# Performance work log

Hardware: AMD Instinct MI355X
Metric: run time of the kernel (lower is better)

The kernel has to match this reference:

```python
"""One inference step of a hybrid decoder layer stack (Hymba-style parallel head groups).

Each layer: sandwich RMSNorm around a parallel token mixer and around a squared-ReLU MLP.
The token mixer is ONE combined input projection whose columns are partitioned into
  [q | k | v] for stick-breaking attention (N_HEADS heads of HEAD_DIM, learned per-head logit bias)
  [x_lru | gate] for a Griffin recurrent branch (width-4 causal depthwise conv -> RG-LRU, times GeLU(gate)).
Group outputs are concatenated and mapped by ONE output projection.
16 learned meta tokens are prepended to prompt sequences (positions 0..15) and dropped from y_prompt.

Inputs:
  x_prompt   (BATCH, SEQ, D_MODEL)
  x_sample   (DEC_BATCH, DEC_SEQ, D_MODEL)
  cache_k    (DEPTH, N_POOL, PAGE_SIZE, N_HEADS, HEAD_DIM)  paged stick-breaking keys
  cache_v    (DEPTH, N_POOL, PAGE_SIZE, N_HEADS, HEAD_DIM)  paged stick-breaking values
  state_h    (DEPTH, DEC_BATCH, LRU_WIDTH)                  RG-LRU hidden state
  state_conv (DEPTH, DEC_BATCH, CONV_WIDTH-1, LRU_WIDTH)    last conv inputs
  page_table (DEC_BATCH, N_PAGES) int32, N_PAGES = PAST_LEN // PAGE_SIZE
  weights (see setup_inputs)

Returns the tuple
  (y_prompt   (BATCH, SEQ, D_MODEL),
   y_sample   (DEC_BATCH, DEC_SEQ, D_MODEL),
   k_prompt   (DEPTH, BATCH, SEQ+N_META, N_HEADS, HEAD_DIM),
   v_prompt   (DEPTH, BATCH, SEQ+N_META, N_HEADS, HEAD_DIM),
   h_prompt   (DEPTH, BATCH, LRU_WIDTH),
   conv_prompt(DEPTH, BATCH, CONV_WIDTH-1, LRU_WIDTH),
   k_sample   (DEPTH, DEC_BATCH, DEC_SEQ, N_HEADS, HEAD_DIM),
   v_sample   (DEPTH, DEC_BATCH, DEC_SEQ, N_HEADS, HEAD_DIM),
   h_sample   (DEPTH, DEC_BATCH, LRU_WIDTH),
   conv_sample(DEPTH, DEC_BATCH, CONV_WIDTH-1, LRU_WIDTH))
"""
import functools
import jax, jax.numpy as jnp
from jax import lax


D_MODEL = 1024
BATCH = 2
SEQ = 8192
DEPTH = 1
DEC_BATCH = 128
DEC_SEQ = 8
PAST_LEN = 2048
PAGE_SIZE = 128

N_META = 16
MIX_WIDTH = D_MODEL
ATTN_WIDTH = MIX_WIDTH // 2
LRU_WIDTH = MIX_WIDTH - ATTN_WIDTH
HEAD_DIM = 64
N_HEADS = ATTN_WIDTH // HEAD_DIM
LRU_BLOCKS = 8
LRU_BLOCK_W = LRU_WIDTH // LRU_BLOCKS
LRU_C = 8.0
CONV_WIDTH = 4
D_FF = 4 * D_MODEL
Q_BLOCK = 128
RMS_EPS = 1e-6
SB_BIAS_INIT = -6.0


def rmsnorm(x, g):
    xf = x.astype(jnp.float32)
    y = xf * lax.rsqrt(jnp.mean(xf * xf, axis=-1, keepdims=True) + RMS_EPS) * g.astype(jnp.float32)
    return y.astype(x.dtype)


def sb_attend(q, q_pos, k, v, k_pos, bias):
    z = jnp.einsum('bqhd,bkhd->bhqk', q.astype(jnp.float32), k.astype(jnp.float32)) * (HEAD_DIM ** -0.5)
    z = z + bias.astype(jnp.float32)[None, :, None, None]
    mask = k_pos[None, :] < q_pos[:, None]
    log_keep = jnp.where(mask, jax.nn.log_sigmoid(-z), 0.0)
    suffix = lax.cumsum(log_keep, axis=3, reverse=True) - log_keep
    w = jnp.where(mask, jnp.exp(jax.nn.log_sigmoid(z) + suffix), 0.0)
    return jnp.einsum('bhqk,bkhd->bqhd', w, v.astype(jnp.float32)).astype(v.dtype)


def sb_prompt(q, k, v, bias):
    B, T = q.shape[0], q.shape[1]
    pos = jnp.arange(T)
    out_meta = sb_attend(q[:, :N_META], pos[:N_META], k, v, pos, bias)
    n_blk = (T - N_META) // Q_BLOCK
    qr = q[:, N_META:].reshape(B, n_blk, Q_BLOCK, N_HEADS, HEAD_DIM).swapaxes(0, 1)
    pr = pos[N_META:].reshape(n_blk, Q_BLOCK)
    out = lax.map(lambda a: sb_attend(a[0], a[1], k, v, pos, bias), (qr, pr))
    out = out.swapaxes(0, 1).reshape(B, T - N_META, N_HEADS, HEAD_DIM)
    return jnp.concatenate([out_meta, out], axis=1)


def sb_sample(q, k, v, bias, cache_k, cache_v, page_table):
    Bd, Tn = q.shape[0], q.shape[1]
    past = page_table.shape[1] * cache_k.shape[1]
    k_past = cache_k[page_table].reshape(Bd, past, N_HEADS, HEAD_DIM).astype(k.dtype)
    v_past = cache_v[page_table].reshape(Bd, past, N_HEADS, HEAD_DIM).astype(v.dtype)
    k_all = jnp.concatenate([k_past, k], axis=1)
    v_all = jnp.concatenate([v_past, v], axis=1)
    pos = jnp.arange(past + Tn)
    return sb_attend(q, pos[past:], k_all, v_all, pos, bias)


def rglru_branch(xl, conv_prev, h_prev, conv_w, conv_b, w_gate_a, b_gate_a, w_gate_x, b_gate_x, lru_lambda):
    B, T, W = xl.shape
    xpad = jnp.concatenate([conv_prev.astype(xl.dtype), xl], axis=1)
    xc = conv_b
    for j in range(CONV_WIDTH):
        xc = xc + xpad[:, j:j + T] * conv_w[j]
    conv_last = xpad[:, -(CONV_WIDTH - 1):]
    xb = xc.reshape(B, T, LRU_BLOCKS, LRU_BLOCK_W)
    r = jax.nn.sigmoid(jnp.einsum('btnc,ncd->btnd', xb, w_gate_a).reshape(B, T, W) + b_gate_a)
    i = jax.nn.sigmoid(jnp.einsum('btnc,ncd->btnd', xb, w_gate_x).reshape(B, T, W) + b_gate_x)
    log_a = -LRU_C * jax.nn.softplus(-lru_lambda.astype(jnp.float32)) * r.astype(jnp.float32)
    a = jnp.exp(log_a)
    b = jnp.sqrt(-jnp.expm1(2.0 * log_a)) * (i * xc).astype(jnp.float32)

    def step(h, ab):
        h = ab[0] * h + ab[1]
        return h, h

    h_last, hs = lax.scan(step, h_prev.astype(jnp.float32), (a.swapaxes(0, 1), b.swapaxes(0, 1)))
    return hs.swapaxes(0, 1).astype(xl.dtype), h_last, conv_last


def layer(x, attend, conv_prev, h_prev, g_mix_pre, g_mix_post, g_mlp_pre, g_mlp_post, w_in,
          conv_w, conv_b, w_gate_a, b_gate_a, w_gate_x, b_gate_x, lru_lambda, w_out, w_up, w_down):
    B, T, _ = x.shape
    hn = rmsnorm(x, g_mix_pre)
    proj = hn @ w_in
    q, k, v, xl, gate = jnp.split(
        proj, [ATTN_WIDTH, 2 * ATTN_WIDTH, 3 * ATTN_WIDTH, 3 * ATTN_WIDTH + LRU_WIDTH], axis=-1)
    q = q.reshape(B, T, N_HEADS, HEAD_DIM)
    k = k.reshape(B, T, N_HEADS, HEAD_DIM)
    v = v.reshape(B, T, N_HEADS, HEAD_DIM)
    attn = attend(q, k, v)
    lru, h_last, conv_last = rglru_branch(xl, conv_prev, h_prev, conv_w, conv_b,
                                          w_gate_a, b_gate_a, w_gate_x, b_gate_x, lru_lambda)
    mixed = jnp.concatenate([attn.reshape(B, T, ATTN_WIDTH), lru * jax.nn.gelu(gate)], axis=-1) @ w_out
    x = x + rmsnorm(mixed, g_mix_post)
    u = jax.nn.relu(rmsnorm(x, g_mlp_pre) @ w_up)
    x = x + rmsnorm((u * u) @ w_down, g_mlp_post)
    return x, k, v, h_last, conv_last


def setup_inputs(seed: int = 0) -> dict:
    key = jax.random.key(seed)
    ks = jax.random.split(key, 24)
    n_pages = PAST_LEN // PAGE_SIZE
    n_pool = (DEC_BATCH * n_pages * 5) // 4
    f32 = jnp.float32
    nrm = lambda k, s, sc: jax.random.normal(k, s, f32) * sc
    page_table = jax.random.permutation(ks[0], n_pool)[:DEC_BATCH * n_pages].reshape(DEC_BATCH, n_pages).astype(jnp.int32)
    u = jax.random.uniform(ks[1], (DEPTH, LRU_WIDTH), f32, 0.9, 0.999)
    s = u ** (1.0 / LRU_C)
    lru_lambda = jnp.log(s) - jnp.log1p(-s)
    return {
        'x_prompt': nrm(ks[2], (BATCH, SEQ, D_MODEL), 1.0),
        'x_sample': nrm(ks[3], (DEC_BATCH, DEC_SEQ, D_MODEL), 1.0),
        'cache_k': nrm(ks[4], (DEPTH, n_pool, PAGE_SIZE, N_HEADS, HEAD_DIM), 1.0),
        'cache_v': nrm(ks[5], (DEPTH, n_pool, PAGE_SIZE, N_HEADS, HEAD_DIM), 1.0),
        'state_h': nrm(ks[6], (DEPTH, DEC_BATCH, LRU_WIDTH), 0.5),
        'state_conv': nrm(ks[7], (DEPTH, DEC_BATCH, CONV_WIDTH - 1, LRU_WIDTH), 1.0),
        'page_table': page_table,
        'meta_tokens': nrm(ks[8], (N_META, D_MODEL), 1.0),
        'g_mix_pre': 1.0 + nrm(ks[9], (DEPTH, D_MODEL), 0.05),
        'g_mix_post': 1.0 + nrm(ks[10], (DEPTH, D_MODEL), 0.05),
        'g_mlp_pre': 1.0 + nrm(ks[11], (DEPTH, D_MODEL), 0.05),
        'g_mlp_post': 1.0 + nrm(ks[12], (DEPTH, D_MODEL), 0.05),
        'w_in': nrm(ks[13], (DEPTH, D_MODEL, 3 * ATTN_WIDTH + 2 * LRU_WIDTH), D_MODEL ** -0.5),
        'sb_bias': SB_BIAS_INIT + nrm(ks[23], (DEPTH, N_HEADS), 0.1),
        'conv_w': nrm(ks[14], (DEPTH, CONV_WIDTH, LRU_WIDTH), CONV_WIDTH ** -0.5),
        'conv_b': nrm(ks[15], (DEPTH, LRU_WIDTH), 0.01),
        'w_gate_a': nrm(ks[16], (DEPTH, LRU_BLOCKS, LRU_BLOCK_W, LRU_BLOCK_W), LRU_BLOCK_W ** -0.5),
        'b_gate_a': nrm(ks[17], (DEPTH, LRU_WIDTH), 0.1),
        'w_gate_x': nrm(ks[18], (DEPTH, LRU_BLOCKS, LRU_BLOCK_W, LRU_BLOCK_W), LRU_BLOCK_W ** -0.5),
        'b_gate_x': nrm(ks[19], (DEPTH, LRU_WIDTH), 0.1),
        'lru_lambda': lru_lambda,
        'w_out': nrm(ks[20], (DEPTH, MIX_WIDTH, D_MODEL), MIX_WIDTH ** -0.5),
        'w_up': nrm(ks[21], (DEPTH, D_MODEL, D_FF), D_MODEL ** -0.5),
        'w_down': nrm(ks[22], (DEPTH, D_FF, D_MODEL), D_FF ** -0.5),
    }


def reference(x_prompt, x_sample, cache_k, cache_v, state_h, state_conv, page_table, meta_tokens,
              g_mix_pre, g_mix_post, g_mlp_pre, g_mlp_post, w_in, sb_bias, conv_w, conv_b, w_gate_a, b_gate_a,
              w_gate_x, b_gate_x, lru_lambda, w_out, w_up, w_down):
    B = x_prompt.shape[0]
    meta = jnp.broadcast_to(meta_tokens.astype(x_prompt.dtype)[None], (B, N_META, D_MODEL))
    xp = jnp.concatenate([meta, x_prompt], axis=1)
    xs = x_sample
    kp_l, vp_l, hp_l, cp_l, ks_l, vs_l, hs_l, cs_l = [], [], [], [], [], [], [], []
    for l in range(DEPTH):
        lw = (g_mix_pre[l], g_mix_post[l], g_mlp_pre[l], g_mlp_post[l], w_in[l], conv_w[l], conv_b[l],
              w_gate_a[l], b_gate_a[l], w_gate_x[l], b_gate_x[l], lru_lambda[l], w_out[l], w_up[l], w_down[l])
        conv0 = jnp.zeros((B, CONV_WIDTH - 1, LRU_WIDTH), xp.dtype)
        h0 = jnp.zeros((B, LRU_WIDTH), jnp.float32)
        attend_p = functools.partial(sb_prompt, bias=sb_bias[l])
        xp, kp, vp, hp, cp = layer(xp, attend_p, conv0, h0, *lw)
        attend_s = functools.partial(sb_sample, bias=sb_bias[l], cache_k=cache_k[l], cache_v=cache_v[l],
                                     page_table=page_table)
        xs, kn, vn, hn, cn = layer(xs, attend_s, state_conv[l], state_h[l], *lw)
        kp_l.append(kp); vp_l.append(vp); hp_l.append(hp); cp_l.append(cp)
        ks_l.append(kn); vs_l.append(vn); hs_l.append(hn); cs_l.append(cn)
    y_prompt = xp[:, N_META:]
    y_sample = xs
    k_prompt = jnp.stack(kp_l, 0)
    v_prompt = jnp.stack(vp_l, 0)
    h_prompt = jnp.stack(hp_l, 0)
    conv_prompt = jnp.stack(cp_l, 0)
    k_sample = jnp.stack(ks_l, 0)
    v_sample = jnp.stack(vs_l, 0)
    h_sample = jnp.stack(hs_l, 0)
    conv_sample = jnp.stack(cs_l, 0)
    return (y_prompt, y_sample, k_prompt, v_prompt, h_prompt, conv_prompt, k_sample, v_sample, h_sample, conv_sample)
```

## Files before the change

### kernel.hip

```cpp
#include <hip/hip_runtime.h>
#include <cstdio>
#include <cstdint>
namespace pg8 {
#define PG8_LAS __attribute__((address_space(3)))
typedef unsigned short bf16_t;
typedef short bf16x8 __attribute__((ext_vector_type(8)));
typedef float f32x4 __attribute__((ext_vector_type(4)));
typedef unsigned u32x4 __attribute__((ext_vector_type(4)));
constexpr int BM = 256, BK = 64, HALF = 128, HTB = HALF * BK * 2  , STAGE_BYTES = 8 * HTB, NXCD = 8, WGM = 8;

__host__ __device__ __forceinline__ int lds_byte(int r, int c) { const int st = (r >> 4) * 2 + (c >> 5), rr = r & 15, cc = c & 31, ob = rr * 64 + cc * 2; return st * 1024 + (ob ^ (((ob >> 9) & 1) << 5)); }
__host__ __device__ __forceinline__ void stage_rc(int b, int& R, int& C) { const int st = b / 1024, sb = b % 1024, swz = sb ^ (((sb >> 9) & 1) << 5); R = (st >> 1) * 16 + swz / 64; C = (st & 1) * 32 + (swz % 64) / 2; }
__host__ __device__ __forceinline__ int perm32(int rho) { const int n = rho >> 4, i = rho & 15; return 8 * (i >> 2) + 4 * n + (i & 3); }

struct Unit { int pm, pn, kb, nk, part; };
struct Gemm { const bf16_t* A; const bf16_t* Bt; int M, N, K; };

struct StaticOrder {
    int nM, nN, nwg, G, c, nkp, lim;
    __host__ __device__ void init(int M, int N, int K, int G_, int c_) { nM = M / BM; nN = N / BM; nwg = nM * nN; G = G_; c = c_; nkp = K / (2 * BK); lim = nwg; }
    __host__ __device__ void unit_of(int L, Unit& u) const {
        int wgid = L; { const int q = nwg / NXCD, r = nwg % NXCD, xcd = wgid % NXCD, off = wgid / NXCD; wgid = (xcd < r ? xcd * (q + 1) : r * (q + 1) + (xcd - r) * q) + off; }
        const int nig = WGM * nN, gid = wgid / nig, fm = gid * WGM, gsz = (nM - fm) < WGM ? (nM - fm) : WGM;
        u.pm = fm + ((wgid % nig) % gsz); u.pn = (wgid % nig) / gsz; u.kb = 0; u.nk = nkp; u.part = 0;
// ... 404 lines not shown
constexpr size_t WS_MIX = 158 * MiB;
constexpr size_t WS_MIXED = 194 * MiB;
constexpr size_t WS_X1 = 266 * MiB;
constexpr size_t WS_XN2 = 338 * MiB;
constexpr size_t WS_H = 374 * MiB;
constexpr size_t WS_DOWN = 514 * MiB;
constexpr size_t WS_HLOC = 586 * MiB, WS_ACUM = 620 * MiB;
constexpr size_t WS_ATOT = 654 * MiB, WS_BTOT = 656 * MiB;
constexpr size_t WS_OPART = 658 * MiB, WS_RPART = 662 * MiB, WS_SLAB = 664 * MiB, WS_RS0 = 728 * MiB, WS_END = 729 * MiB;
static_assert((size_t)MPAD * D * 2 <= 36 * MiB && (size_t)MPAD * 512 * 2 <= WS_SPLIT && (size_t)MPAD * D * 4 <= 72 * MiB && (size_t)MPAD * FF * 2 <= 140 * MiB && (size_t)MP * 512 * 4 <= 34 * MiB, "ws map");
constexpr int CW_BAR = 4096, CW_CNTB = 8192, CW_CNTC = 8256;

constexpr int RING_BYTES = 131072;
constexpr int LDSCTL_OFF = RING_BYTES, MISC_OFF = LDSCTL_OFF + 320;
constexpr int LDS_BYTES = 163840;

__device__ __forceinline__ float wave_sum(float v) {
#pragma unroll
    for (int o = 1; o < 64; o <<= 1) v += __shfl_xor(v, o);
    return v;
}
__device__ __forceinline__ void p0_transpose_item(const float* W, int K, int N, bf16* WT, int row_off, LAS float* scr, int item, int lane) {
    const int nblk = N / 32, kb = item / nblk, nb = item % nblk, k0 = 64 * kb, n0 = 32 * nb;
#pragma unroll 8
    for (int i = 0; i < 32; ++i) { const int kk = 2 * i + (lane >> 5); scr[kk * 33 + (lane & 31)] = W[(size_t)(k0 + kk) * N + n0 + (lane & 31)]; }
    LDS_WAIT(); asm volatile("" ::: "memory");
    const int c = lane & 7;
#pragma unroll
    for (int j = 0; j < 4; ++j) { const int n = (lane >> 3) + 8 * j; const LAS float* s = scr + (8 * c) * 33 + n;
        v4u o; o.x = pk2(s[0 * 33], s[1 * 33]); o.y = pk2(s[2 * 33], s[3 * 33]); o.z = pk2(s[4 * 33], s[5 * 33]); o.w = pk2(s[6 * 33], s[7 * 33]);
        *(GAS v4u*)(WT + (size_t)(row_off + n0 + n) * K + k0 + 8 * c) = o; }
    LDS_WAIT(); asm volatile("" ::: "memory");
}
__device__ __forceinline__ const float* xrow_ptr(int r, const float* xp, const float* xs, const float* meta) {
    if (r < MP) { const int b = r >= TP ? 1 : 0; const int t = r - b * TP; return t < NMETA ? meta + (size_t)t * D : xp + ((size_t)b * SEQ + (t - NMETA)) * D; }
    return xs + (size_t)(r - MP) * D;
}
__device__ __forceinline__ float dot4(f32x4 a) { return (a.x * a.x + a.y * a.y) + (a.z * a.z + a.w * a.w); }
__device__ __forceinline__ f32x4 unpack4(unsigned long long w) { const unsigned lo = (unsigned)w, hi = (unsigned)(w >> 32); return (f32x4){__builtin_bit_cast(float, lo << 16), __builtin_bit_cast(float, lo & 0xffff0000u), __builtin_bit_cast(float, hi << 16), __builtin_bit_cast(float, hi & 0xffff0000u)}; }
__device__ __forceinline__ unsigned long long pack4(f32x4 v) { return (unsigned long long)pk2(v.x, v.y) | ((unsigned long long)pk2(v.z, v.w) << 32); }
__device__ __forceinline__ void rms_row_to_bf16(const float* xrow, const float* g, bf16* orow, float* rs, int lane) {
    const GAS f32x4* xr = (const GAS f32x4*)xrow + lane; const GAS f32x4* gr = (const GAS f32x4*)g + lane;
    f32x4 v[4]; float s = 0.f;
#pragma unroll
    for (int j = 0; j < 4; ++j) { v[j] = xr[64 * j]; s += dot4(v[j]); }
    const float sd = sqrtf(wave_sum(s) * (1.f / D) + RMS_EPS), rstd = 1.0f / sd;
    if (lane == 0) *rs = sd;
    GAS unsigned long long* o8 = (GAS unsigned long long*)orow + lane;
// ... 455 lines not shown
    const float dir = 1.f - __expf(x);
    return x > -0.25f ? ser : dir;
}
template <int MODE>
__device__ __forceinline__ void lru_phase(LAS unsigned char* wl, int vcu, int G, int n, const LruC& P) {
    int lane_ = threadIdx.x & 63; asm volatile("" : "+v"(lane_));
    const int lane = lane_, r32 = lane & 31, hi = lane >> 5, ch = n * 64 + lane;
    LAS bf16* XA = (LAS bf16*)wl;
    LAS f32x2v* LAG = (LAS f32x2v*)(wl + 4608);
    bf16x8 Ba[2][4], Bx[2][4];
#pragma unroll
    for (int dh = 0; dh < 2; ++dh)
#pragma unroll
        for (int ks = 0; ks < 4; ++ks) {
            const GAS float* wq = (const GAS float*)(P.wga + ((n * 64 + 16 * ks + 8 * hi) * 64 + 32 * dh + r32));
            const GAS float* xq = (const GAS float*)(P.wgx + ((n * 64 + 16 * ks + 8 * hi) * 64 + 32 * dh + r32));
            sb::u32x4 a, x; a.x = pk2(wq[0], wq[64]); a.y = pk2(wq[128], wq[192]); a.z = pk2(wq[256], wq[320]); a.w = pk2(wq[384], wq[448]);
            x.x = pk2(xq[0], xq[64]); x.y = pk2(xq[128], xq[192]); x.z = pk2(xq[256], xq[320]); x.w = pk2(xq[384], xq[448]);
            Ba[dh][ks] = __builtin_bit_cast(bf16x8, a); Bx[dh][ks] = __builtin_bit_cast(bf16x8, x); }
    float bac[2], bxc[2], spc[2];
#pragma unroll
    for (int dh = 0; dh < 2; ++dh) { const int d = n * 64 + 32 * dh + r32; bac[dh] = P.bga[d]; bxc[dh] = P.bgx[d]; spc[dh] = 8.0f * log1pf(__expf(-P.lam[d])); }
    const float cw0 = P.convw[ch], cw1 = P.convw[512 + ch], cw2 = P.convw[1024 + ch], cw3 = P.convw[1536 + ch], cb = P.convb[ch];
    for (int tile = vcu; tile < NT_ALL; tile += G) {
        const bool samp = tile >= NT_PROMPT;
        int row0, nv, b = 0, c = 0;
        if (!samp) { b = tile / NTILE_B; c = tile - b * NTILE_B; nv = c == 0 ? 16 : 32; row0 = b * TP + (c == 0 ? 0 : 16 + 32 * (c - 1)); }
        else { row0 = MP + (tile - NT_PROMPT) * 32; nv = 32; }
        unsigned xr[18];
        const bool first = samp || c == 0;
#pragma unroll
        for (int t = 0; t < 36; t += 2) { const int r0 = t - 3, r1 = t - 2;
            const int q0 = row0 + r0 < 0 ? 0 : row0 + r0, q1 = row0 + r1 < 0 ? 0 : row0 + r1;
            unsigned lo = (unsigned)P.XL[(size_t)q0 * 512 + ch], hi16 = (unsigned)P.XL[(size_t)q1 * 512 + ch];
            lo = (r0 < nv && (!first || r0 >= 0)) ? lo : 0u; hi16 = (t + 1 < 35 && r1 < nv && (!first || r1 >= 0)) ? hi16 : 0u;
            xr[t >> 1] = lo | (hi16 << 16); }
        unsigned gr[16];
        if (MODE >= 1) {
#pragma unroll
            for (int t = 0; t < 32; t += 2) { unsigned lo = (unsigned)P.GATE[(size_t)(row0 + t) * 512 + ch], hi16 = (unsigned)P.GATE[(size_t)(row0 + t + 1) * 512 + ch];
                lo = (t < nv) ? lo : 0u; hi16 = (t + 1 < nv) ? hi16 : 0u; gr[t >> 1] = lo | (hi16 << 16); }
        }
#define LRU_XR(t) __builtin_bit_cast(float, ((t) & 1) ? (xr[(t) >> 1] & 0xffff0000u) : (xr[(t) >> 1] << 16))
#define LRU_GR(t) __builtin_bit_cast(float, ((t) & 1) ? (gr[(t) >> 1] & 0xffff0000u) : (gr[(t) >> 1] << 16))
        float scv[12], shv[4];
        {
#pragma unroll
            for (int q = 0; q < 4; ++q) { const int bd = samp ? ((row0 - MP) >> 3) + q : q;
#pragma unroll
                for (int j = 0; j < 3; ++j) scv[3 * q + j] = P.sconv[(bd * 3 + j) * 512 + ch];
                shv[q] = (MODE >= 1) ? P.sh[bd * 512 + ch] : 0.f; }
        }
        float hst = 0.f, A = 1.f;
        if (MODE == 1 && !samp && c > 0) {
            const int seg = lane >> 4, q = lane & 15, cs = (c + 3) >> 2, lo = seg * cs, hi_ = (lo + cs) < c ? (lo + cs) : c;
            f32x4 A4 = (f32x4){1.f, 1.f, 1.f, 1.f}, B4 = (f32x4){0.f, 0.f, 0.f, 0.f};
            const float* ap = P.ATOT + (size_t)(b * NTILE_B) * 512 + n * 64 + 4 * q; const float* bp = P.BTOT + (size_t)(b * NTILE_B) * 512 + n * 64 + 4 * q;
#pragma unroll 8
            for (int cc = lo; cc < hi_; ++cc) { const f32x4 av = *(const f32x4*)(ap + (size_t)cc * 512), bv = *(const f32x4*)(bp + (size_t)cc * 512); B4 = av * B4 + bv; A4 = av * A4; }
#pragma unroll
            for (int j = 0; j < 4; ++j) LAG[seg * 64 + 4 * q + j] = (f32x2v){A4[j], B4[j]};
            asm volatile("s_waitcnt lgkmcnt(0)" ::: "memory");
#pragma unroll
            for (int sg = 0; sg < 4; ++sg) { const f32x2v ab = LAG[sg * 64 + lane]; hst = ab.x * hst + ab.y; }
            asm volatile("s_waitcnt lgkmcnt(0)" ::: "memory");
        }
        float x0 = LRU_XR(0), x1 = LRU_XR(1), x2 = LRU_XR(2);
#pragma unroll
        for (int t = 0; t < 32; ++t) {
            if ((t & 7) == 0) { x0 = samp ? scv[3 * (t >> 3)] : x0; x1 = samp ? scv[3 * (t >> 3) + 1] : x1; x2 = samp ? scv[3 * (t >> 3) + 2] : x2; }
            const float x3 = LRU_XR(t + 3);
            const float xc = cb + x0 * cw0 + x1 * cw1 + x2 * cw2 + x3 * cw3;
            XA[t * 72 + lane] = (bf16)f2bf(xc);
            x0 = x1; x1 = x2; x2 = x3;
        }
// ... 154 lines not shown
    const float* g_mix_pre = (const float*)args.in[8]; const float* g_mix_post = (const float*)args.in[9];
    const float* g_mlp_pre = (const float*)args.in[10]; const float* g_mlp_post = (const float*)args.in[11];
    const float* w_in = (const float*)args.in[12]; const float* sb_bias = (const float*)args.in[13];
    const float* conv_w = (const float*)args.in[14]; const float* conv_b = (const float*)args.in[15];
    const float* w_gate_a = (const float*)args.in[16]; const float* b_gate_a = (const float*)args.in[17];
    const float* w_gate_x = (const float*)args.in[18]; const float* b_gate_x = (const float*)args.in[19];
    const float* lru_lambda = (const float*)args.in[20]; const float* w_out = (const float*)args.in[21];
    const float* w_up = (const float*)args.in[22]; const float* w_down = (const float*)args.in[23];
    float* out = args.out;
    bf16* WT_IN = (bf16*)(ws + WS_WIN); bf16* WT_OUT = (bf16*)(ws + WS_WOUT); bf16* WT_UP = (bf16*)(ws + WS_WUP); bf16* WT_DN = (bf16*)(ws + WS_WDN);
    bf16* XN = (bf16*)(ws + WS_XN); bf16* QB = (bf16*)(ws + WS_Q); bf16* KB = (bf16*)(ws + WS_K); bf16* VB = (bf16*)(ws + WS_V); bf16* XLB = (bf16*)(ws + WS_XL); bf16* GATEB = (bf16*)(ws + WS_GATE);
    bf16* MIX = (bf16*)(ws + WS_MIX); float* MIXED = (float*)(ws + WS_MIXED); float* X1 = (float*)(ws + WS_X1); bf16* XN2 = (bf16*)(ws + WS_XN2); bf16* HB = (bf16*)(ws + WS_H); float* DOWN = (float*)(ws + WS_DOWN);
    float* RS0 = (float*)(ws + WS_RS0); float* RS2 = RS0 + MPAD;
    float* OPART = (float*)(ws + WS_OPART); float* RPART = (float*)(ws + WS_RPART);

    for (int u = tid; u < (LDS_BYTES - LDSCTL_OFF) / 4; u += NWAVES * 64) ((LAS unsigned*)(L + LDSCTL_OFF))[u] = 0u;
    __syncthreads();
    XcdBarrier bar = xcd_barrier_post((unsigned*)(ctl + CW_BAR), MISC + 8);
    const int gw = vcu * NWAVES + wave, NGW = G * NWAVES;

    {
        LAS float* scr = (LAS float*)(L + wave * 16384);
        constexpr int I_IN = (D / 64) * (NPROJ / 32), I_OUT = (D / 64) * (D / 32), I_UP = (D / 64) * (FF / 32), I_DN = (FF / 64) * (D / 32);
        { int l0 = lane; asm volatile("" : "+v"(l0));
          const GAS f32x4* gq = (const GAS f32x4*)g_mix_pre + l0; f32x4 gg[4];
#pragma unroll
          for (int j = 0; j < 4; ++j) gg[j] = gq[64 * j];
#define P0_LOADB(V_, MB_) do { _Pragma("unroll") for (int r = 0; r < 3; ++r) { const int m_ = (MB_) + r * NGW; const int mc_ = m_ < MREAL ? m_ : MREAL - 1; \
              const GAS f32x4* xr_ = (const GAS f32x4*)xrow_ptr(mc_, x_prompt, x_sample, meta) + l0; _Pragma("unroll") for (int j = 0; j < 4; ++j) V_[r][j] = xr_[64 * j]; } } while (0)
#define P0_DOB(V_, MB_) do { _Pragma("unroll") for (int r = 0; r < 3; ++r) { const int m = (MB_) + r * NGW; \
              if (m < MREAL) { float sq = 0.f; _Pragma("unroll") for (int j = 0; j < 4; ++j) sq += dot4(V_[r][j]); \
                  const float sd = sqrtf(wave_sum(sq) * (1.f / D) + RMS_EPS), rstd = 1.0f / sd; if (l0 == 0) RS0[m] = sd; \
                  GAS unsigned long long* o8 = (GAS unsigned long long*)(XN + (size_t)m * D) + l0; _Pragma("unroll") for (int j = 0; j < 4; ++j) o8[64 * j] = pack4(V_[r][j] * rstd * gg[j]); } \
              else if (m < MPAD) { GAS unsigned long long* a = (GAS unsigned long long*)(XN + (size_t)m * D) + l0; GAS unsigned long long* b2 = (GAS unsigned long long*)(MIX + (size_t)m * D) + l0; GAS unsigned long long* c2 = (GAS unsigned long long*)(XN2 + (size_t)m * D) + l0; \
                  _Pragma("unroll") for (int j = 0; j < 4; ++j) { a[64 * j] = 0ull; b2[64 * j] = 0ull; c2[64 * j] = 0ull; } } } } while (0)
          f32x4 va[3][4], vb[3][4];
          P0_LOADB(va, gw);
          for (int it = gw; it < I_IN; it += NGW) p0_transpose_item(w_in, D, NPROJ, WT_IN, 0, scr, it, lane);
          for (int mb = gw; mb < MPAD; mb += 6 * NGW) {
              if (mb + 3 * NGW < MPAD) P0_LOADB(vb, mb + 3 * NGW);
              P0_DOB(va, mb);
              if (mb + 3 * NGW < MPAD) { if (mb + 6 * NGW < MPAD) P0_LOADB(va, mb + 6 * NGW); P0_DOB(vb, mb + 3 * NGW); }
          }
#undef P0_LOADB
#undef P0_DOB
        }
    }
    xcd_barrier(bar);

    {
        pg8::Gemm g{XN, WT_IN, MPAD, NPROJ, D}; pg8::StaticOrder S; S.init(MPAD, NPROJ, D, G, bx);
        pg8::EpiProj E{QB, (size_t)WS_SPLIT / 2, QSCALE, out + O_KP, out + O_VP, out + O_KS, out + O_VS, MP, MREAL};
        pg8::gemm_phase<pg8::EpiProj, pg8::StaticOrder, true, true>(L, g, S, E);
    }
    xcd_barrier(bar);

    const LruC LP{XLB, GATEB, MIX, (float*)(ws + WS_ATOT), (float*)(ws + WS_BTOT), (unsigned*)(ws + WS_HLOC),
                  w_gate_a, b_gate_a, w_gate_x, b_gate_x, conv_w, conv_b, lru_lambda, state_h, state_conv, out + O_HP, out + O_CP, out + O_HS, out + O_CS};

    {
#define ATT_QBASE(ui) ((ui) >= 1024 ? -64 : 64 + 128 * ((((ui) >> 8) == 0) ? ((ui) & 15) : (((ui) >> 8) == 1) ? 31 - ((ui) & 15) : (((ui) >> 8) == 2) ? 32 + ((ui) & 15) : 63 - ((ui) & 15)))
        int natt = 0;
        const int meta_bh = (vcu >= G - 16) ? G - 1 - vcu : -1;
        for (int ui = vcu; ui < 1024; ui += G) natt += sb::attn_unit_pipe4_barriers(ATT_QBASE(ui));
        if (meta_bh >= 0) natt += sb::attn_unit4_barriers(-64);
        if (wave < 4) {
            for (int ui = vcu; ui < 1024; ui += G) {
                const int bh = (ui & 255) >> 4;
                sb::attn_unit_pipe4(L, bh >> 3, bh & 7, ATT_QBASE(ui), QB, KB, VB, MIX, sb_bias[bh & 7] * LOG2E);
            }
            if (meta_bh >= 0) sb::attn_unit4(L, meta_bh >> 3, meta_bh & 7, -64, QB, KB, VB, MIX, sb_bias[meta_bh & 7] * LOG2E);
        } else {
            int nb = 0; sb::AttLoader ld; ld.init(L, wave - 4, threadIdx.x & 63, KB, VB, vcu, G);
            for (int du = vcu; du < 2 * DEC_B; du += G)
                for (int hh = 0; hh < 2; ++hh) { const int h = (wave - 4) + 4 * hh;
                    sb::decode_item(L + (wave == 7 ? 147456 : 69632 + (wave - 4) * 16384), du >> 1, h, du & 1, QB, cache_k, cache_v, page_table, out + O_KS, out + O_VS, sb_bias[h] * LOG2E, OPART, RPART, nb, natt, DEC_LAT, ld); }
            while (nb < natt) { asm volatile("s_waitcnt vmcnt(0)\n\ts_barrier" ::: "memory"); ++nb; ld.tick(); }
        }
#undef ATT_QBASE
        __syncthreads();
        lru_phase<0>(L + wave * LRU_WAVE_LDS, vcu, G, wave, LP);
        if (vcu >= 34) {
            __syncthreads();
            LAS float* scr = (LAS float*)(L + wave * 16384);
            int lane3 = threadIdx.x & 63; asm volatile("" : "+v"(lane3));
            for (int it = (vcu - 34) * NWAVES + wave; it < (D / 64) * (D / 32); it += (G - 34) * NWAVES) p0_transpose_item(w_out, D, D, WT_OUT, 0, scr, it, lane3);
        }
    }
    xcd_barrier(bar);

    lru_rescan(L + wave * LRU_WAVE_LDS, vcu, G, wave, LP);
    dec_combine(vcu, G, MIX, OPART, RPART);
    xcd_barrier(bar);

    {
        pg8::Gemm g{MIX, WT_OUT, MPAD, D, D}; pg8::StaticOrder S; S.init(64 * 256, D, D, G, bx);
        pg8::EpiBf16P E{(pg8::bf16_t*)MIXED, D};
        pg8::gemm_phase<pg8::EpiBf16P, pg8::StaticOrder, true, true>(L, g, S, E);
        xcd_arrive(bar);
        if (bx < 20) {
            OneUnitOrder S1; S1.u0.pm = 64 + (bx >> 2); S1.u0.pn = bx & 3; S1.u0.kb = 0; S1.u0.nk = D / 128; S1.u0.part = 0;
            pg8::gemm_phase<pg8::EpiBf16P, OneUnitOrder, true, true>(L, g, S1, E);
            cnt_arrive((unsigned*)(ctl + CW_CNTC));
        } else {
            IDLE_CU_COPY_N(20, w_up, D, FF, WT_UP);
            IDLE_CU_COPY_N(20, w_down, FF, D, WT_DN);
        }
    }

    { int lane5 = threadIdx.x & 63; asm volatile("" : "+v"(lane5)); const int lane = lane5;
    f32x4 ig0[4], g1v[4], g2v[4];
#pragma unroll
    for (int j = 0; j < 4; ++j) { const f32x4 gp = ((const GAS f32x4*)g_mix_pre + lane)[64 * j]; ig0[j] = (f32x4){1.f / gp.x, 1.f / gp.y, 1.f / gp.z, 1.f / gp.w}; g1v[j] = ((const GAS f32x4*)g_mix_post + lane)[64 * j]; g2v[j] = ((const GAS f32x4*)g_mlp_pre + lane)[64 * j]; }
    unsigned long long nm[4], nx[4]; float nsd = 0.f;
#define P5_LOAD(mm) do { const GAS unsigned long long* mr_ = (const GAS unsigned long long*)((const bf16*)MIXED + (size_t)(mm) * D) + lane; const GAS unsigned long long* xr_ = (const GAS unsigned long long*)(XN + (size_t)(mm) * D) + lane; \
        _Pragma("unroll") for (int j = 0; j < 4; ++j) { nm[j] = mr_[64 * j]; nx[j] = xr_[64 * j]; } nsd = RS0[(mm)]; } while (0)
    for (int pass = 0; pass < 2; ++pass) {
    if (pass == 0 && bx < 20) continue;
    if (wave == 0) { if (pass == 0) xcd_wait_wave(bar); else { if (bx < 20) xcd_wait_wave(bar); cnt_wait_wave((unsigned*)(ctl + CW_CNTC), 20u, bar.bar); } }
    __syncthreads();
    const int r0 = pass == 0 ? (bx - 20) * NWAVES + wave : 64 * 256 + gw, rstep = pass == 0 ? (G - 20) * NWAVES : NGW, rend = pass == 0 ? 64 * 256 : MREAL;
    if (r0 < rend) P5_LOAD(r0);
    for (int m = r0; m < rend; m += rstep) {
        f32x4 v[4], xv[4]; float s = 0.f; const float sd0 = nsd;
#pragma unroll
        for (int j = 0; j < 4; ++j) { v[j] = unpack4(nm[j]); xv[j] = unpack4(nx[j]); }
        if (m + rstep < rend) P5_LOAD(m + rstep);
#pragma unroll
        for (int j = 0; j < 4; ++j) s += dot4(v[j]);
        const float rstd = 1.0f / sqrtf(wave_sum(s) * (1.f / D) + RMS_EPS);
        float s2 = 0.f;
#pragma unroll
        for (int j = 0; j < 4; ++j) { xv[j] = xv[j] * sd0 * ig0[j] + v[j] * rstd * g1v[j]; s2 += dot4(xv[j]); }
        const float sd2 = sqrtf(wave_sum(s2) * (1.f / D) + RMS_EPS), rstd2 = 1.0f / sd2;
        if (lane == 0) RS2[m] = sd2;
        GAS unsigned long long* o8 = (GAS unsigned long long*)(XN2 + (size_t)m * D) + lane;
#pragma unroll
        for (int j = 0; j < 4; ++j) o8[64 * j] = pack4(xv[j] * rstd2 * g2v[j]);
    }
    }
#undef P5_LOAD
    }
    xcd_barrier(bar);

    unsigned* cntB = (unsigned*)(ctl + CW_CNTB);
    int late_u = -1, early_rank = -1;
    { pg8::StaticOrder sd; sd.init(64 * 256, D, FF, G, bx); pg8::Unit ud; sd.next(0, ud);
      const int x = ud.pm >> 3, pl = ud.pm & 7, nl = x < 4 ? 3 : 2;
      if (pl < nl) late_u = (x < 4 ? 12 * x : 48 + 8 * (x - 4)) + pl * 4 + ud.pn;
      else early_rank = (x < 4 ? 20 * x : 80 + 24 * (x - 4)) + (pl - nl) * 4 + ud.pn; }
    {
        pg8::Gemm g{XN2, WT_UP, MPAD, FF, D}; pg8::StaticOrder S; S.init(64 * 256, FF, D, G, bx);
        pg8::EpiRelu2 E{HB, FF};
        pg8::gemm_phase<pg8::EpiRelu2, pg8::StaticOrder, true, true>(L, g, S, E);
        xcd_arrive(bar);
        if (late_u >= 0) {
            const int u = late_u;
            OneUnitOrder S1; S1.u0.pm = 64 + (u >> 4); S1.u0.pn = u & 15; S1.u0.kb = 0; S1.u0.nk = D / 128; S1.u0.part = 0;
            pg8::gemm_phase<pg8::EpiRelu2, OneUnitOrder, true, true>(L, g, S1, E);
            cnt_arrive(cntB);
        }
    }
    {
        pg8::Gemm g{HB, WT_DN, MPAD, D, FF}; DownOrder S; S.so.init(64 * 256, D, FF, G, bx); S.b = &bar; S.cntB = cntB;
        S.slice = (early_rank >= 0 && early_rank < 160) ? early_rank : -1;
        pg8::EpiBf16Slab E{(pg8::bf16_t*)DOWN, D, (float*)(ws + WS_SLAB)};
        pg8::gemm_phase<pg8::EpiBf16Slab, DownOrder, true, true>(L, g, S, E);
    }
    xcd_barrier(bar);

    { int lane8 = threadIdx.x & 63; asm volatile("" : "+v"(lane8)); const int lane = lane8;
    LAS unsigned char* tab = L;
    for (int t = tid; t < (MPAD / 256) * 4; t += NWAVES * 64) tab[t] = 0;
    __syncthreads();
    if (tid < 20) tab[(64 + (tid >> 2)) * 4 + (tid & 3)] = (unsigned char)(1 + tid);
    __syncthreads();
    const float* slab = (const float*)(ws + WS_SLAB); const int NS8 = 8;
    f32x4 ig2[4];
#pragma unroll
    for (int j = 0; j < 4; ++j) { const f32x4 gp = ((const GAS f32x4*)g_mlp_pre + lane)[64 * j]; ig2[j] = (f32x4){1.f / gp.x, 1.f / gp.y, 1.f / gp.z, 1.f / gp.w}; }
    unsigned long long nd[4], nx[4]; float nsd = 0.f;
#define P8_LOAD(mm) do { const GAS unsigned long long* dr_ = (const GAS unsigned long long*)((const bf16*)DOWN + (size_t)(mm) * D) + lane; const GAS unsigned long long* xr_ = (const GAS unsigned long long*)(XN2 + (size_t)(mm) * D) + lane; \
        _Pragma("unroll") for (int j = 0; j < 4; ++j) { nd[j] = dr_[64 * j]; nx[j] = xr_[64 * j]; } nsd = RS2[(mm)]; } while (0)
    if (gw < MREAL) P8_LOAD(gw);
    const GAS f32x4* g1 = (const GAS f32x4*)g_mlp_post + lane;
    for (int m = gw; m < MREAL; m += NGW) {
        f32x4 v[4], x1v[4]; float s = 0.f; const float sd2 = nsd;
#pragma unroll
        for (int j = 0; j < 4; ++j) { v[j] = unpack4(nd[j]); x1v[j] = unpack4(nx[j]); }
        if (m + NGW < MREAL) P8_LOAD(m + NGW);
        float* dst = nullptr;
        if (m < MP) { const int b = m >= TP ? 1 : 0; const int t = m - b * TP; if (t >= NMETA) dst = out + O_YP + ((size_t)b * SEQ + (t - NMETA)) * D; }
        else dst = out + O_YS + (size_t)(m - MP) * D;
        if (dst == nullptr) continue;
#pragma unroll
        for (int j = 0; j < 4; ++j) {
            const int e1 = tab[(m >> 8) * 4 + j];
            if (e1 != 0) { f32x4 a4 = (f32x4){0.f, 0.f, 0.f, 0.f}; const GAS unsigned long long* sp = (const GAS unsigned long long*)((const bf16*)slab + (size_t)(e1 - 1) * NS8 * 65536 + (size_t)(m & 255) * 256) + lane;
                   for (int sl = 0; sl < NS8; ++sl) a4 = a4 + unpack4(sp[(size_t)sl * 16384]); v[j] = a4; }
            s += dot4(v[j]); }
        const float rstd = 1.0f / sqrtf(wave_sum(s) * (1.f / D) + RMS_EPS);
        GAS f32x4* o4 = (GAS f32x4*)dst + lane;
#pragma unroll
        for (int j = 0; j < 4; ++j) o4[64 * j] = x1v[j] * sd2 * ig2[j] + v[j] * rstd * g1[64 * j];
    }
#undef P8_LOAD
    }
}

extern "C" void kernel_launch(void* const* d_in, const int* in_sizes, int n_in, void* d_out, int out_size, void* d_ws, size_t ws_size, hipStream_t stream) {
    static int grid = 0;
    if (grid == 0) {
        if (n_in != 24 || out_size != (int)O_END || ws_size < WS_END) { fprintf(stderr, "kernel_launch: unexpected shapes: n_in %d out %d ws %zu\n", n_in, out_size, ws_size); grid = -1; return; }
        int dev = 0, cus = 0, per_cu = 0;
        if (hipGetDevice(&dev) != hipSuccess || hipDeviceGetAttribute(&cus, hipDeviceAttributeMultiprocessorCount, dev) != hipSuccess) { grid = -1; return; }
        if (hipFuncSetAttribute((const void*)hymba_fwd, hipFuncAttributeMaxDynamicSharedMemorySize, LDS_BYTES) != hipSuccess) { fprintf(stderr, "kernel_launch: hipFuncSetAttribute failed\n"); grid = -1; return; }
        if (hipOccupancyMaxActiveBlocksPerMultiprocessor(&per_cu, (const void*)hymba_fwd, NWAVES * 64, LDS_BYTES) != hipSuccess || per_cu < 1)
            fprintf(stderr, "kernel_launch: note: occupancy query reports %d workgroups per CU\n", per_cu);
        (void)hipGetLastError();
        grid = cus;
    }
    if (grid < 0) return;
    if (hipMemsetAsync((char*)d_ws + WS_CTL, 0, CTL_ZERO_BYTES, stream) != hipSuccess) return;
    Args a{};
    for (int i = 0; i < 24; ++i) a.in[i] = d_in[i];
    a.out = (float*)d_out; a.ws = (unsigned char*)d_ws;
    hipLaunchKernelGGL(hymba_fwd, dim3(grid), dim3(NWAVES * 64), LDS_BYTES, stream, a);
// ... 4 lines not shown
```

Baseline: 867.7 us.

## Split grid barriers into arrive/wait and hide weight transposes behind them

Several full grid barriers become split arrive/wait pairs. Weight transposes for w_down, w_out and w_up are moved into the gaps between arrive and wait, so they overlap barrier latency instead of running on idle CUs. The out-projection tail now uses 40 split-K workgroups writing fp32 slabs that are reduced in the norm pass. The change also adds register prefetch of the next LRU tile's inputs, nontemporal loads in streaming passes, and a simplified prologue RMSNorm loop. Together these add complexity and register pressure, and they change the ordering of phases and the number of workgroups on the tail.

```diff
diff --git a/kernel.hip b/kernel.hip
--- a/kernel.hip
+++ b/kernel.hip
@@ -450,8 +450,11 @@
 }
 __device__ __forceinline__ void p0_transpose_item(const float* W, int K, int N, bf16* WT, int row_off, LAS float* scr, int item, int lane) {
     const int nblk = N / 32, kb = item / nblk, nb = item % nblk, k0 = 64 * kb, n0 = 32 * nb;
-#pragma unroll 8
-    for (int i = 0; i < 32; ++i) { const int kk = 2 * i + (lane >> 5); scr[kk * 33 + (lane & 31)] = W[(size_t)(k0 + kk) * N + n0 + (lane & 31)]; }
+    float wv[32];
+#pragma unroll
+    for (int i = 0; i < 32; ++i) { const int kk = 2 * i + (lane >> 5); wv[i] = __builtin_nontemporal_load(W + (size_t)(k0 + kk) * N + n0 + (lane & 31)); }
+#pragma unroll
+    for (int i = 0; i < 32; ++i) { const int kk = 2 * i + (lane >> 5); scr[kk * 33 + (lane & 31)] = wv[i]; }
     LDS_WAIT(); asm volatile("" ::: "memory");
     const int c = lane & 7;
 #pragma unroll
@@ -953,6 +956,12 @@
 #pragma unroll
     for (int dh = 0; dh < 2; ++dh) { const int d = n * 64 + 32 * dh + r32; bac[dh] = P.bga[d]; bxc[dh] = P.bgx[d]; spc[dh] = 8.0f * log1pf(__expf(-P.lam[d])); }
     const float cw0 = P.convw[ch], cw1 = P.convw[512 + ch], cw2 = P.convw[1024 + ch], cw3 = P.convw[1536 + ch], cb = P.convb[ch];
+    unsigned rx[36]; float rs[12];
+#define LRU_PREF(tile_) do { const int tl_ = (tile_); const bool sp_ = tl_ >= NT_PROMPT; int r0_; \
+        if (!sp_) { const int b_ = tl_ / NTILE_B, c_ = tl_ - b_ * NTILE_B; r0_ = b_ * TP + (c_ == 0 ? 0 : 16 + 32 * (c_ - 1)); } else r0_ = MP + (tl_ - NT_PROMPT) * 32; \
+        _Pragma("unroll") for (int t = 0; t < 36; ++t) { const int q_ = r0_ + t - 3 < 0 ? 0 : r0_ + t - 3; rx[t] = (unsigned)P.XL[(size_t)q_ * 512 + ch]; } \
+        _Pragma("unroll") for (int q = 0; q < 4; ++q) { const int bd_ = sp_ ? ((r0_ - MP) >> 3) + q : q; _Pragma("unroll") for (int j = 0; j < 3; ++j) rs[3 * q + j] = P.sconv[(bd_ * 3 + j) * 512 + ch]; } } while (0)
+    if (vcu < NT_ALL) LRU_PREF(vcu);
     for (int tile = vcu; tile < NT_ALL; tile += G) {
         const bool samp = tile >= NT_PROMPT;
         int row0, nv, b = 0, c = 0;
@@ -962,8 +971,7 @@
         const bool first = samp || c == 0;
 #pragma unroll
         for (int t = 0; t < 36; t += 2) { const int r0 = t - 3, r1 = t - 2;
-            const int q0 = row0 + r0 < 0 ? 0 : row0 + r0, q1 = row0 + r1 < 0 ? 0 : row0 + r1;
-            unsigned lo = (unsigned)P.XL[(size_t)q0 * 512 + ch], hi16 = (unsigned)P.XL[(size_t)q1 * 512 + ch];
+            unsigned lo = rx[t], hi16 = rx[t + 1];
             lo = (r0 < nv && (!first || r0 >= 0)) ? lo : 0u; hi16 = (t + 1 < 35 && r1 < nv && (!first || r1 >= 0)) ? hi16 : 0u;
             xr[t >> 1] = lo | (hi16 << 16); }
         unsigned gr[16];
@@ -979,9 +987,10 @@
 #pragma unroll
             for (int q = 0; q < 4; ++q) { const int bd = samp ? ((row0 - MP) >> 3) + q : q;
 #pragma unroll
-                for (int j = 0; j < 3; ++j) scv[3 * q + j] = P.sconv[(bd * 3 + j) * 512 + ch];
+                for (int j = 0; j < 3; ++j) scv[3 * q + j] = rs[3 * q + j];
                 shv[q] = (MODE >= 1) ? P.sh[bd * 512 + ch] : 0.f; }
         }
+        if (tile + G < NT_ALL) LRU_PREF(tile + G);
         float hst = 0.f, A = 1.f;
         if (MODE == 1 && !samp && c > 0) {
             const int seg = lane >> 4, q = lane & 15, cs = (c + 3) >> 2, lo = seg * cs, hi_ = (lo + cs) < c ? (lo + cs) : c;
@@ -1182,38 +1191,50 @@
     {
         LAS float* scr = (LAS float*)(L + wave * 16384);
         constexpr int I_IN = (D / 64) * (NPROJ / 32), I_OUT = (D / 64) * (D / 32), I_UP = (D / 64) * (FF / 32), I_DN = (FF / 64) * (D / 32);
+        for (int it = gw; it < I_IN; it += NGW) p0_transpose_item(w_in, D, NPROJ, WT_IN, 0, scr, it, lane);
         { int l0 = lane; asm volatile("" : "+v"(l0));
           const GAS f32x4* gq = (const GAS f32x4*)g_mix_pre + l0; f32x4 gg[4];
 #pragma unroll
           for (int j = 0; j < 4; ++j) gg[j] = gq[64 * j];
-#define P0_LOADB(V_, MB_) do { _Pragma("unroll") for (int r = 0; r < 3; ++r) { const int m_ = (MB_) + r * NGW; const int mc_ = m_ < MREAL ? m_ : MREAL - 1; \
-              const GAS f32x4* xr_ = (const GAS f32x4*)xrow_ptr(mc_, x_prompt, x_sample, meta) + l0; _Pragma("unroll") for (int j = 0; j < 4; ++j) V_[r][j] = xr_[64 * j]; } } while (0)
-#define P0_DOB(V_, MB_) do { _Pragma("unroll") for (int r = 0; r < 3; ++r) { const int m = (MB_) + r * NGW; \
-              if (m < MREAL) { float sq = 0.f; _Pragma("unroll") for (int j = 0; j < 4; ++j) sq += dot4(V_[r][j]); \
-                  const float sd = sqrtf(wave_sum(sq) * (1.f / D) + RMS_EPS), rstd = 1.0f / sd; if (l0 == 0) RS0[m] = sd; \
-                  GAS unsigned long long* o8 = (GAS unsigned long long*)(XN + (size_t)m * D) + l0; _Pragma("unroll") for (int j = 0; j < 4; ++j) o8[64 * j] = pack4(V_[r][j] * rstd * gg[j]); } \
-              else if (m < MPAD) { GAS unsigned long long* a = (GAS unsigned long long*)(XN + (size_t)m * D) + l0; GAS unsigned long long* b2 = (GAS unsigned long long*)(MIX + (size_t)m * D) + l0; GAS unsigned long long* c2 = (GAS unsigned long long*)(XN2 + (size_t)m * D) + l0; \
-                  _Pragma("unroll") for (int j = 0; j < 4; ++j) { a[64 * j] = 0ull; b2[64 * j] = 0ull; c2[64 * j] = 0ull; } } } } while (0)
-          f32x4 va[3][4], vb[3][4];
-          P0_LOADB(va, gw);
-          for (int it = gw; it < I_IN; it += NGW) p0_transpose_item(w_in, D, NPROJ, WT_IN, 0, scr, it, lane);
-          for (int mb = gw; mb < MPAD; mb += 6 * NGW) {
-              if (mb + 3 * NGW < MPAD) P0_LOADB(vb, mb + 3 * NGW);
-              P0_DOB(va, mb);
-              if (mb + 3 * NGW < MPAD) { if (mb + 6 * NGW < MPAD) P0_LOADB(va, mb + 6 * NGW); P0_DOB(vb, mb + 3 * NGW); }
+          for (int mb = gw; mb < MPAD; mb += 3 * NGW) {
+            f32x4 v[3][4];
+#pragma unroll
+            for (int r = 0; r < 3; ++r) { const int m = mb + r * NGW; const int mc = m < MREAL ? m : MREAL - 1;
+                const GAS f32x4* xr = (const GAS f32x4*)xrow_ptr(mc, x_prompt, x_sample, meta) + l0;
+#pragma unroll
+                for (int j = 0; j < 4; ++j) v[r][j] = __builtin_nontemporal_load(xr + 64 * j); }
+#pragma unroll
+            for (int r = 0; r < 3; ++r) { const int m = mb + r * NGW;
+                if (m < MREAL) {
+                    float sq = 0.f;
+#pragma unroll
+                    for (int j = 0; j < 4; ++j) sq += dot4(v[r][j]);
+                    const float sd = sqrtf(wave_sum(sq) * (1.f / D) + RMS_EPS), rstd = 1.0f / sd;
+                    if (l0 == 0) RS0[m] = sd;
+                    GAS unsigned long long* o8 = (GAS unsigned long long*)(XN + (size_t)m * D) + l0;
+#pragma unroll
+                    for (int j = 0; j < 4; ++j) o8[64 * j] = pack4(v[r][j] * rstd * gg[j]);
+                } else if (m < MPAD) { GAS unsigned long long* a = (GAS unsigned long long*)(XN + (size_t)m * D) + l0; GAS unsigned long long* b2 = (GAS unsigned long long*)(MIX + (size_t)m * D) + l0; GAS unsigned long long* c2 = (GAS unsigned long long*)(XN2 + (size_t)m * D) + l0;
+#pragma unroll
+                    for (int j = 0; j < 4; ++j) { a[64 * j] = 0ull; b2[64 * j] = 0ull; c2[64 * j] = 0ull; } }
+            }
           }
-#undef P0_LOADB
-#undef P0_DOB
-        }
-    }
-    xcd_barrier(bar);
+        }
+    }
+    xcd_arrive(bar);
+    {   LAS float* scr = (LAS float*)(L + wave * 16384);
+        int lane3 = threadIdx.x & 63; asm volatile("" : "+v"(lane3));
+        for (int it = gw; it < (FF / 64) * (D / 32); it += NGW) p0_transpose_item(w_down, FF, D, WT_DN, 0, scr, it, lane3);
+    }
+    if (wave == 0) xcd_wait_wave(bar);
+    __syncthreads();
 
     {
         pg8::Gemm g{XN, WT_IN, MPAD, NPROJ, D}; pg8::StaticOrder S; S.init(MPAD, NPROJ, D, G, bx);
         pg8::EpiProj E{QB, (size_t)WS_SPLIT / 2, QSCALE, out + O_KP, out + O_VP, out + O_KS, out + O_VS, MP, MREAL};
         pg8::gemm_phase<pg8::EpiProj, pg8::StaticOrder, true, true>(L, g, S, E);
     }
-    xcd_barrier(bar);
+    xcd_arrive(bar);
 
     const LruC LP{XLB, GATEB, MIX, (float*)(ws + WS_ATOT), (float*)(ws + WS_BTOT), (unsigned*)(ws + WS_HLOC),
                   w_gate_a, b_gate_a, w_gate_x, b_gate_x, conv_w, conv_b, lru_lambda, state_h, state_conv, out + O_HP, out + O_CP, out + O_HS, out + O_CS};
@@ -1224,6 +1245,8 @@
         const int meta_bh = (vcu >= G - 16) ? G - 1 - vcu : -1;
         for (int ui = vcu; ui < 1024; ui += G) natt += sb::attn_unit_pipe4_barriers(ATT_QBASE(ui));
         if (meta_bh >= 0) natt += sb::attn_unit4_barriers(-64);
+        if (wave == 0) xcd_wait_wave(bar);
+        __syncthreads();
         if (wave < 4) {
             for (int ui = vcu; ui < 1024; ui += G) {
                 const int bh = (ui & 255) >> 4;
@@ -1240,31 +1263,36 @@
 #undef ATT_QBASE
         __syncthreads();
         lru_phase<0>(L + wave * LRU_WAVE_LDS, vcu, G, wave, LP);
-        if (vcu >= 34) {
-            __syncthreads();
-            LAS float* scr = (LAS float*)(L + wave * 16384);
-            int lane3 = threadIdx.x & 63; asm volatile("" : "+v"(lane3));
-            for (int it = (vcu - 34) * NWAVES + wave; it < (D / 64) * (D / 32); it += (G - 34) * NWAVES) p0_transpose_item(w_out, D, D, WT_OUT, 0, scr, it, lane3);
-        }
-    }
-    xcd_barrier(bar);
+    }
+    xcd_arrive(bar);
+    {   LAS float* scr = (LAS float*)(L + wave * 16384);
+        int lane3 = threadIdx.x & 63; asm volatile("" : "+v"(lane3));
+        for (int it = NGW - 1 - gw; it < (D / 64) * (D / 32); it += NGW) p0_transpose_item(w_out, D, D, WT_OUT, 0, scr, it, lane3);
+    }
+    if (wave == 0) xcd_wait_wave(bar);
+    __syncthreads();
 
     lru_rescan(L + wave * LRU_WAVE_LDS, vcu, G, wave, LP);
     dec_combine(vcu, G, MIX, OPART, RPART);
-    xcd_barrier(bar);
+    xcd_arrive(bar);
+    {   LAS float* scr = (LAS float*)(L + wave * 16384);
+        int lane3 = threadIdx.x & 63; asm volatile("" : "+v"(lane3));
+        for (int it = gw; it < (D / 64) * (FF / 32); it += NGW) p0_transpose_item(w_up, D, FF, WT_UP, 0, scr, it, lane3);
+    }
+    if (wave == 0) xcd_wait_wave(bar);
+    __syncthreads();
 
     {
         pg8::Gemm g{MIX, WT_OUT, MPAD, D, D}; pg8::StaticOrder S; S.init(64 * 256, D, D, G, bx);
         pg8::EpiBf16P E{(pg8::bf16_t*)MIXED, D};
         pg8::gemm_phase<pg8::EpiBf16P, pg8::StaticOrder, true, true>(L, g, S, E);
         xcd_arrive(bar);
-        if (bx < 20) {
-            OneUnitOrder S1; S1.u0.pm = 64 + (bx >> 2); S1.u0.pn = bx & 3; S1.u0.kb = 0; S1.u0.nk = D / 128; S1.u0.part = 0;
-            pg8::gemm_phase<pg8::EpiBf16P, OneUnitOrder, true, true>(L, g, S1, E);
+        if (bx < 40) {
+            const int e = bx >> 1, sl = bx & 1;
+            OneUnitOrder S1; S1.u0.pm = 64 + (e >> 2); S1.u0.pn = e & 3; S1.u0.nk = (D / 128) / 2; S1.u0.kb = sl * S1.u0.nk; S1.u0.part = 1 + bx;
+            pg8::EpiBf16Slab E2{(pg8::bf16_t*)MIXED, D, (float*)(ws + WS_SLAB)};
+            pg8::gemm_phase<pg8::EpiBf16Slab, OneUnitOrder, true, true>(L, g, S1, E2);
             cnt_arrive((unsigned*)(ctl + CW_CNTC));
-        } else {
-            IDLE_CU_COPY_N(20, w_up, D, FF, WT_UP);
-            IDLE_CU_COPY_N(20, w_down, FF, D, WT_DN);
         }
     }
 
@@ -1274,18 +1302,24 @@
     for (int j = 0; j < 4; ++j) { const f32x4 gp = ((const GAS f32x4*)g_mix_pre + lane)[64 * j]; ig0[j] = (f32x4){1.f / gp.x, 1.f / gp.y, 1.f / gp.z, 1.f / gp.w}; g1v[j] = ((const GAS f32x4*)g_mix_post + lane)[64 * j]; g2v[j] = ((const GAS f32x4*)g_mlp_pre + lane)[64 * j]; }
     unsigned long long nm[4], nx[4]; float nsd = 0.f;
 #define P5_LOAD(mm) do { const GAS unsigned long long* mr_ = (const GAS unsigned long long*)((const bf16*)MIXED + (size_t)(mm) * D) + lane; const GAS unsigned long long* xr_ = (const GAS unsigned long long*)(XN + (size_t)(mm) * D) + lane; \
-        _Pragma("unroll") for (int j = 0; j < 4; ++j) { nm[j] = mr_[64 * j]; nx[j] = xr_[64 * j]; } nsd = RS0[(mm)]; } while (0)
+        _Pragma("unroll") for (int j = 0; j < 4; ++j) { nm[j] = __builtin_nontemporal_load(mr_ + 64 * j); nx[j] = __builtin_nontemporal_load(xr_ + 64 * j); } nsd = RS0[(mm)]; } while (0)
     for (int pass = 0; pass < 2; ++pass) {
-    if (pass == 0 && bx < 20) continue;
-    if (wave == 0) { if (pass == 0) xcd_wait_wave(bar); else { if (bx < 20) xcd_wait_wave(bar); cnt_wait_wave((unsigned*)(ctl + CW_CNTC), 20u, bar.bar); } }
+    if (pass == 0 && bx < 40) continue;
+    if (wave == 0) { if (pass == 0) xcd_wait_wave(bar); else { if (bx < 40) xcd_wait_wave(bar); cnt_wait_wave((unsigned*)(ctl + CW_CNTC), 40u, bar.bar); } }
     __syncthreads();
-    const int r0 = pass == 0 ? (bx - 20) * NWAVES + wave : 64 * 256 + gw, rstep = pass == 0 ? (G - 20) * NWAVES : NGW, rend = pass == 0 ? 64 * 256 : MREAL;
+    const int r0 = pass == 0 ? (bx - 40) * NWAVES + wave : 64 * 256 + gw, rstep = pass == 0 ? (G - 40) * NWAVES : NGW, rend = pass == 0 ? 64 * 256 : MREAL;
     if (r0 < rend) P5_LOAD(r0);
     for (int m = r0; m < rend; m += rstep) {
         f32x4 v[4], xv[4]; float s = 0.f; const float sd0 = nsd;
 #pragma unroll
         for (int j = 0; j < 4; ++j) { v[j] = unpack4(nm[j]); xv[j] = unpack4(nx[j]); }
         if (m + rstep < rend) P5_LOAD(m + rstep);
+        if (pass == 1) {
+#pragma unroll
+            for (int j = 0; j < 4; ++j) { const int e = ((m >> 8) - 64) * 4 + j;
+                const GAS unsigned long long* sp = (const GAS unsigned long long*)((const bf16*)(ws + WS_SLAB) + (size_t)(2 * e) * 65536 + (size_t)(m & 255) * 256) + lane;
+                v[j] = unpack4(sp[0]) + unpack4(sp[16384]); }
+        }
 #pragma unroll
         for (int j = 0; j < 4; ++j) s += dot4(v[j]);
         const float rstd = 1.0f / sqrtf(wave_sum(s) * (1.f / D) + RMS_EPS);
@@ -1301,7 +1335,7 @@
     }
 #undef P5_LOAD
     }
-    xcd_barrier(bar);
+    xcd_arrive(bar);
 
     unsigned* cntB = (unsigned*)(ctl + CW_CNTB);
     int late_u = -1, early_rank = -1;
@@ -1309,6 +1343,8 @@
       const int x = ud.pm >> 3, pl = ud.pm & 7, nl = x < 4 ? 3 : 2;
       if (pl < nl) late_u = (x < 4 ? 12 * x : 48 + 8 * (x - 4)) + pl * 4 + ud.pn;
       else early_rank = (x < 4 ? 20 * x : 80 + 24 * (x - 4)) + (pl - nl) * 4 + ud.pn; }
+    if (wave == 0) xcd_wait_wave(bar);
+    __syncthreads();
     {
         pg8::Gemm g{XN2, WT_UP, MPAD, FF, D}; pg8::StaticOrder S; S.init(64 * 256, FF, D, G, bx);
         pg8::EpiRelu2 E{HB, FF};
@@ -1327,7 +1363,7 @@
         pg8::EpiBf16Slab E{(pg8::bf16_t*)DOWN, D, (float*)(ws + WS_SLAB)};
         pg8::gemm_phase<pg8::EpiBf16Slab, DownOrder, true, true>(L, g, S, E);
     }
-    xcd_barrier(bar);
+    xcd_arrive(bar);
 
     { int lane8 = threadIdx.x & 63; asm volatile("" : "+v"(lane8)); const int lane = lane8;
     LAS unsigned char* tab = L;
@@ -1339,11 +1375,15 @@
     f32x4 ig2[4];
 #pragma unroll
     for (int j = 0; j < 4; ++j) { const f32x4 gp = ((const GAS f32x4*)g_mlp_pre + lane)[64 * j]; ig2[j] = (f32x4){1.f / gp.x, 1.f / gp.y, 1.f / gp.z, 1.f / gp.w}; }
+    f32x4 g1r[4];
+#pragma unroll
+    for (int j = 0; j < 4; ++j) g1r[j] = ((const GAS f32x4*)g_mlp_post + lane)[64 * j];
+    if (wave == 0) xcd_wait_wave(bar);
+    __syncthreads();
     unsigned long long nd[4], nx[4]; float nsd = 0.f;
 #define P8_LOAD(mm) do { const GAS unsigned long long* dr_ = (const GAS unsigned long long*)((const bf16*)DOWN + (size_t)(mm) * D) + lane; const GAS unsigned long long* xr_ = (const GAS unsigned long long*)(XN2 + (size_t)(mm) * D) + lane; \
-        _Pragma("unroll") for (int j = 0; j < 4; ++j) { nd[j] = dr_[64 * j]; nx[j] = xr_[64 * j]; } nsd = RS2[(mm)]; } while (0)
+        _Pragma("unroll") for (int j = 0; j < 4; ++j) { nd[j] = __builtin_nontemporal_load(dr_ + 64 * j); nx[j] = __builtin_nontemporal_load(xr_ + 64 * j); } nsd = RS2[(mm)]; } while (0)
     if (gw < MREAL) P8_LOAD(gw);
-    const GAS f32x4* g1 = (const GAS f32x4*)g_mlp_post + lane;
     for (int m = gw; m < MREAL; m += NGW) {
         f32x4 v[4], x1v[4]; float s = 0.f; const float sd2 = nsd;
 #pragma unroll
@@ -1362,7 +1402,7 @@
         const float rstd = 1.0f / sqrtf(wave_sum(s) * (1.f / D) + RMS_EPS);
         GAS f32x4* o4 = (GAS f32x4*)dst + lane;
 #pragma unroll
-        for (int j = 0; j < 4; ++j) o4[64 * j] = x1v[j] * sd2 * ig2[j] + v[j] * rstd * g1[64 * j];
+        for (int j = 0; j < 4; ++j) o4[64 * j] = x1v[j] * sd2 * ig2[j] + v[j] * rstd * g1r[j];
     }
 #undef P8_LOAD
     }
```

New measurement: 832.4 us. 1.04x faster.
